# Performance work log

Measured on AMD Instinct MI355X. Metric: run time of the kernel, lower is better.

Reference implementation:

```python
"""Hybrid decoder trunk: 4 layers of parallel head-group token mixing + SwiGLU FFN.

Each layer: RMSNorm -> one combined input projection whose columns are split among
four mixers (chunked causal gMLP spatial gating, multi-scale causal pooling,
sliding-window GQA with attention sinks + shared T5 relative bias, stick-breaking
attention) -> per-mixer output RMSNorm -> concat -> one output projection -> residual;
then RMSNorm -> SwiGLU FFN -> residual. Final RMSNorm.

Input  x: (BATCH, SEQ, D_MODEL) float32. Output: (BATCH, SEQ, D_MODEL).
"""
import math
import jax, jax.numpy as jnp
from jax import lax

D_MODEL = 1024
BATCH = 16
SEQ = 2048
DEPTH = 4

HEAD_DIM = 64
N_MIXERS = 4
GROUP_WIDTH = D_MODEL // N_MIXERS
GROUP_HEADS = GROUP_WIDTH // HEAD_DIM
CHUNK = 128
POOL_WINDOWS = (2, 4, 8, 16)
POOL_GROUPS = len(POOL_WINDOWS)
POOL_GROUP_DIM = GROUP_WIDTH // POOL_GROUPS
WINDOW = 128
SWA_Q_HEADS = GROUP_HEADS
SWA_KV_HEADS = 2
SWA_GROUP = SWA_Q_HEADS // SWA_KV_HEADS
SB_HEADS = GROUP_HEADS
SB_BLOCK = 128
N_BUCKETS = 32
MAX_DISTANCE = 128
D_FF = ((8 * D_MODEL // 3 + 255) // 256) * 256
EPS = 1e-6

IN_SIZES = (GROUP_WIDTH, GROUP_WIDTH, GROUP_WIDTH,
            GROUP_WIDTH, SWA_KV_HEADS * HEAD_DIM, SWA_KV_HEADS * HEAD_DIM,
            GROUP_WIDTH, GROUP_WIDTH, GROUP_WIDTH)
D_IN = sum(IN_SIZES)


def _split_points():
    pts, acc = [], 0
    for s in IN_SIZES[:-1]:
        acc += s
        pts.append(acc)
    return pts


def _rmsnorm(x, g):
    xf = x.astype(jnp.float32)
    y = xf * lax.rsqrt(jnp.mean(xf * xf, axis=-1, keepdims=True) + EPS)
    return (y * g.astype(jnp.float32)).astype(x.dtype)


def _layernorm_noaffine(x):
    xf = x.astype(jnp.float32)
    mu = jnp.mean(xf, axis=-1, keepdims=True)
    xc = xf - mu
    y = xc * lax.rsqrt(jnp.mean(xc * xc, axis=-1, keepdims=True) + EPS)
    return y.astype(x.dtype)


def _chunked_sgu(u, v, w_s, b_s):
    """gMLP spatial gating unit inside 128-position chunks, causal.
    u, v: (B,S,GW); w_s: (H,CHUNK,CHUNK); b_s: (H,CHUNK)."""
    B, S, _ = u.shape
    nc = S // CHUNK
    u = jax.nn.gelu(u)
    v = _layernorm_noaffine(jax.nn.gelu(v).reshape(B, nc, CHUNK, GROUP_HEADS, HEAD_DIM))
    causal = jnp.tril(jnp.ones((CHUNK, CHUNK), w_s.dtype))
    w = w_s * causal[None]
    mix = jnp.einsum('hts,bnshd->bnthd', w, v) + b_s.T[None, None, :, :, None]
    return u * mix.reshape(B, S, GROUP_WIDTH)


def _multiscale_pool(p, w_pool, scale):
    """Trailing-window mean (windows 2,4,8,16 per channel group) minus the token,
    per-group linear map, per-channel scale. p: (B,S,GW)."""
    B, S, _ = p.shape
    pg = p.reshape(B, S, POOL_GROUPS, POOL_GROUP_DIM)
    csum = jnp.cumsum(pg.astype(jnp.float32), axis=1)
    csum = jnp.pad(csum, ((0, 0), (1, 0), (0, 0), (0, 0)))
    t = jnp.arange(S)[:, None]
    win = jnp.array(POOL_WINDOWS, jnp.int32)[None, :]
    start = jnp.maximum(t + 1 - win, 0)
    gidx = jnp.arange(POOL_GROUPS)[None, :]
    window_sum = csum[:, 1:] - csum[:, start, gidx]
    count = (t + 1 - start).astype(jnp.float32)
    pooled = window_sum / count[None, :, :, None]
    y = pooled.astype(p.dtype) - pg
    y = jnp.einsum('bsgc,gcd->bsgd', y, w_pool)
    return y.reshape(B, S, GROUP_WIDTH) * scale


def _t5_bucket(dist):
    """Causal T5 bucketing of distance t - s >= 0 into N_BUCKETS log-spaced buckets."""
    max_exact = N_BUCKETS // 2
    df = jnp.maximum(dist, 1).astype(jnp.float32)
    large = max_exact + (jnp.log(df / max_exact) / math.log(MAX_DISTANCE / max_exact)
                         * (N_BUCKETS - max_exact)).astype(jnp.int32)
    large = jnp.minimum(large, N_BUCKETS - 1)
    return jnp.where(dist < max_exact, dist, large)


def _swa_sink_attention(q, k, v, sinks, rel_bias):
    """Sliding-window (128) GQA with per-head sink logits and T5 bias, banded blocks.
    q: (B,S,GW); k,v: (B,S,KV*HD); sinks: (Hq,); rel_bias: (N_BUCKETS,Hq)."""
    B, S, _ = q.shape
    nb = S // WINDOW
    qb = q.reshape(B, nb, WINDOW, SWA_KV_HEADS, SWA_GROUP, HEAD_DIM)
    kb = k.reshape(B, nb, WINDOW, SWA_KV_HEADS, HEAD_DIM)
    vb = v.reshape(B, nb, WINDOW, SWA_KV_HEADS, HEAD_DIM)
    pad = ((0, 0), (1, 0), (0, 0), (0, 0), (0, 0))
    k2 = jnp.concatenate([jnp.pad(kb, pad)[:, :-1], kb], axis=2)
    v2 = jnp.concatenate([jnp.pad(vb, pad)[:, :-1], vb], axis=2)
    logits = jnp.einsum('bnqhgd,bnkhd->bnhgqk', qb, k2,
                        preferred_element_type=jnp.float32) * (HEAD_DIM ** -0.5)
    dist = (jnp.arange(WINDOW)[:, None] + WINDOW) - jnp.arange(2 * WINDOW)[None, :]
    in_window = (dist >= 0) & (dist < WINDOW)
    bias = rel_bias.astype(jnp.float32)[_t5_bucket(jnp.clip(dist, 0, WINDOW - 1))]
    bias = bias.transpose(2, 0, 1).reshape(SWA_KV_HEADS, SWA_GROUP, WINDOW, 2 * WINDOW)
    not_pad = (jnp.arange(nb)[:, None] > 0) | (jnp.arange(2 * WINDOW)[None, :] >= WINDOW)
    mask = in_window[None] & not_pad[:, None, :]
    logits = jnp.where(mask[None, :, None, None], logits + bias, -1e30)
    sink = jnp.broadcast_to(sinks.astype(jnp.float32).reshape(SWA_KV_HEADS, SWA_GROUP, 1, 1),
                            logits.shape[:-1] + (1,))
    probs = jax.nn.softmax(jnp.concatenate([logits, sink], axis=-1), axis=-1)[..., :-1]
    out = jnp.einsum('bnhgqk,bnkhd->bnqhgd', probs.astype(v.dtype), v2)
    return out.reshape(B, S, GROUP_WIDTH)


def _stick_breaking_attention(q, k, v):
    """Strictly causal stick-breaking attention, swept in 128-query blocks.
    A[t,s] = sigmoid(z_ts) * prod_{s<j<t} (1 - sigmoid(z_tj)), in log space.
    q,k,v: (B,S,GW)."""
    B, S, _ = q.shape
    nb = S // SB_BLOCK
    kh = k.reshape(B, S, SB_HEADS, HEAD_DIM)
    vh = v.reshape(B, S, SB_HEADS, HEAD_DIM)
    qb = q.reshape(B, nb, SB_BLOCK, SB_HEADS, HEAD_DIM).transpose(1, 0, 2, 3, 4)
    key_pos = jnp.arange(S)
    scale = HEAD_DIM ** -0.5

    def block(args):
        qblk, n = args
        z = jnp.einsum('bqhd,bkhd->bhqk', qblk, kh,
                       preferred_element_type=jnp.float32) * scale
        q_pos = n * SB_BLOCK + jnp.arange(SB_BLOCK)
        causal = key_pos[None, :] < q_pos[:, None]
        log_1m = jnp.where(causal, jax.nn.log_sigmoid(-z), 0.0)
        tail = lax.cumsum(log_1m, axis=3, reverse=True) - log_1m
        w = jnp.where(causal, jnp.exp(jax.nn.log_sigmoid(z) + tail), 0.0)
        return jnp.einsum('bhqk,bkhd->bqhd', w.astype(v.dtype), vh)

    out = lax.map(block, (qb, jnp.arange(nb)))
    return out.transpose(1, 0, 2, 3, 4).reshape(B, S, GROUP_WIDTH)


def setup_inputs(seed: int = 0) -> dict:
    key = jax.random.key(seed)
    ks = jax.random.split(key, 16)
    f32 = jnp.float32
    nrm = lambda k, shape, s: jax.random.normal(k, shape, f32) * s
    return {
        "x": jax.random.normal(ks[0], (BATCH, SEQ, D_MODEL), f32),
        "w_in": nrm(ks[1], (DEPTH, D_MODEL, D_IN), D_MODEL ** -0.5),
        "w_out": nrm(ks[2], (DEPTH, D_MODEL, D_MODEL), D_MODEL ** -0.5),
        "sgu_w": nrm(ks[3], (DEPTH, GROUP_HEADS, CHUNK, CHUNK), CHUNK ** -0.5),
        "sgu_b": 1.0 + nrm(ks[4], (DEPTH, GROUP_HEADS, CHUNK), 0.02),
        "pool_w": nrm(ks[5], (DEPTH, POOL_GROUPS, POOL_GROUP_DIM, POOL_GROUP_DIM), POOL_GROUP_DIM ** -0.5),
        "pool_scale": 1.0 + nrm(ks[6], (DEPTH, GROUP_WIDTH), 0.02),
        "swa_sinks": nrm(ks[7], (DEPTH, SWA_Q_HEADS), 1.0),
        "rel_bias": nrm(ks[8], (N_BUCKETS, SWA_Q_HEADS), 0.5),
        "mix_out_gain": 1.0 + nrm(ks[9], (DEPTH, D_MODEL), 0.02),
        "norm_mix": 1.0 + nrm(ks[10], (DEPTH, D_MODEL), 0.02),
        "norm_ffn": 1.0 + nrm(ks[11], (DEPTH, D_MODEL), 0.02),
        "w_gate_up": nrm(ks[12], (DEPTH, D_MODEL, 2 * D_FF), D_MODEL ** -0.5),
        "w_down": nrm(ks[13], (DEPTH, D_FF, D_MODEL), D_FF ** -0.5),
        "norm_final": 1.0 + nrm(ks[14], (D_MODEL,), 0.02),
    }


def reference(x, w_in, w_out, sgu_w, sgu_b, pool_w, pool_scale, swa_sinks, rel_bias,
              mix_out_gain, norm_mix, norm_ffn, w_gate_up, w_down, norm_final):
    B, S, _ = x.shape
    splits = _split_points()
    for l in range(DEPTH):
        h = _rmsnorm(x, norm_mix[l])
        proj = h @ w_in[l]
        a_u, a_v, b_in, c_q, c_k, c_v, d_q, d_k, d_v = jnp.split(proj, splits, axis=-1)
        y_a = _chunked_sgu(a_u, a_v, sgu_w[l], sgu_b[l])
        y_b = _multiscale_pool(b_in, pool_w[l], pool_scale[l])
        y_c = _swa_sink_attention(c_q, c_k, c_v, swa_sinks[l], rel_bias)
        y_d = _stick_breaking_attention(d_q, d_k, d_v)
        ycat = jnp.stack([y_a, y_b, y_c, y_d], axis=2)
        ycat = _rmsnorm(ycat, mix_out_gain[l].reshape(N_MIXERS, GROUP_WIDTH))
        x = x + ycat.reshape(B, S, D_MODEL) @ w_out[l]
        h = _rmsnorm(x, norm_ffn[l])
        gate, up = jnp.split(h @ w_gate_up[l], 2, axis=-1)
        x = x + (jax.nn.silu(gate) * up) @ w_down[l]
    return _rmsnorm(x, norm_final)
```

## Files before the change

### kernel.hip

```cpp
#include <hip/hip_runtime.h>
#include <hip/hip_cooperative_groups.h>
#include <cstdio>
#include <cstdint>
namespace cg = cooperative_groups;
namespace pg8 {
#define PG8_LAS __attribute__((address_space(3)))
typedef unsigned short bf16_t;
typedef short bf16x8 __attribute__((ext_vector_type(8)));
typedef float f32x4 __attribute__((ext_vector_type(4)));
typedef unsigned u32x4 __attribute__((ext_vector_type(4)));
constexpr int BM = 256, BK = 64, HALF = 128, HTB = HALF * BK * 2  , STAGE_BYTES = 8 * HTB, NXCD = 8, WGM = 8;

__host__ __device__ __forceinline__ int lds_byte(int r, int c) { const int st = (r >> 4) * 2 + (c >> 5), rr = r & 15, cc = c & 31, ob = rr * 64 + cc * 2; return st * 1024 + (ob ^ (((ob >> 9) & 1) << 5)); }
__host__ __device__ __forceinline__ void stage_rc(int b, int& R, int& C) { const int st = b / 1024, sb = b % 1024, swz = sb ^ (((sb >> 9) & 1) << 5); R = (st >> 1) * 16 + swz / 64; C = (st & 1) * 32 + (swz % 64) / 2; }
__host__ __device__ __forceinline__ int perm32(int rho) { const int n = rho >> 4, i = rho & 15; return 8 * (i >> 2) + 4 * n + (i & 3); }

struct Unit { int pm, pn; };
struct Gemm { const bf16_t* A; const bf16_t* Bt; int M, N, K; };

struct StaticOrder {
    int nM, nN, nwg, G, c;
    __host__ __device__ void init(int M, int N, int G_, int c_) { nM = M / BM; nN = N / BM; nwg = nM * nN; G = G_; c = c_; }
    __host__ __device__ bool next(int i, Unit& u) const {
        const long L = (long)i * G + c; if (L >= nwg) return false;
// ... 198 lines not shown
        float rsv[2][4];
#pragma unroll
        for (int ai = 0; ai < 2; ++ai)
#pragma unroll
            for (int m = 0; m < 4; ++m) rsv[ai][m] = rstd_of(ss, row0 + ai * HALF + m * 16);
#pragma unroll
        for (int ai = 0; ai < 2; ++ai)
#pragma unroll
            for (int m = 0; m < 4; ++m) { const int row = row0 + ai * HALF + m * 16; const float rs = rsv[ai][m]; bf16_t* rowp = O + (size_t)row * DFF + col0;
                float h[8];
#pragma unroll
                for (int n = 0; n < 2; ++n)
#pragma unroll
                    for (int e = 0; e < 4; ++e) { const float g = acc[ai][0][m][n][e] * rs, up = acc[ai][1][m][n][e] * rs; h[n * 4 + e] = g * up * __builtin_amdgcn_rcpf(1.0f + fexp(-g)); }
                u32x4 w; w.x = pk2(h[0], h[1]); w.y = pk2(h[2], h[3]); w.z = pk2(h[4], h[5]); w.w = pk2(h[6], h[7]);
                *(u32x4*)rowp = w;
                if (m & 1) CFENCE(); }
    }
};
struct EpiRes {
    static constexpr bool PERM = true, AFTER_DRAIN = false;
    const float* xin32; float* xout32; bf16_t* xb; float* ss; LAS float* P;
    __device__ __forceinline__ void operator()(const f32x4 (&acc)[2][2][4][2], const Unit& u, int wr, int wc, int fr, int fq) const {
        const int row0 = u.pm * BM + wr * 64 + fr, col0 = u.pn * BM + wc * 32 + 8 * fq;
#pragma unroll
        for (int ai = 0; ai < 2; ++ai)
#pragma unroll
            for (int m = 0; m < 4; ++m) { const int row = row0 + ai * HALF + m * 16; const size_t off = (size_t)row * DM + col0; float q = 0.f;
#pragma unroll
                for (int bj = 0; bj < 2; ++bj) { f32x4 r0, r1;
                    if (xin32) { r0 = *(const f32x4*)(xin32 + off + bj * HALF); r1 = *(const f32x4*)(xin32 + off + bj * HALF + 4); }
                    else { const u32x4 t = *(const u32x4*)(xb + off + bj * HALF); r0 = (f32x4){bflo(t.x), bfhi(t.x), bflo(t.y), bfhi(t.y)}; r1 = (f32x4){bflo(t.z), bfhi(t.z), bflo(t.w), bfhi(t.w)}; }
                    const f32x4 v0 = r0 + acc[ai][bj][m][0], v1 = r1 + acc[ai][bj][m][1];
                    q += ssq4(v0) + ssq4(v1);
                    if (xout32) { *(f32x4*)(xout32 + off + bj * HALF) = v0; *(f32x4*)(xout32 + off + bj * HALF + 4) = v1; }
                    else { u32x4 w; w.x = pk2(v0[0], v0[1]); w.y = pk2(v0[2], v0[3]); w.z = pk2(v1[0], v1[1]); w.w = pk2(v1[2], v1[3]); *(u32x4*)(xb + off + bj * HALF) = w; } }
                q += __shfl_xor(q, 16); q += __shfl_xor(q, 32);
                if (fq == 0) P[(ai * HALF + wr * 64 + m * 16 + fr) * 4 + wc] = q;
                if (m & 1) CFENCE(); }
        asm volatile("s_waitcnt lgkmcnt(0)" ::: "memory"); __builtin_amdgcn_s_barrier(); asm volatile("" ::: "memory");
        const int t = wr * 256 + wc * 64 + fq * 16 + fr;
        if (t < 256) { const f32x4 pp = *(const LAS f32x4*)(P + t * 4); ss[(size_t)(u.pm * BM + t) * 4 + u.pn] = (pp.x + pp.y) + (pp.z + pp.w); }
    }
};
}

__device__ __forceinline__ void transpose_item(const float* W, int K, int N, bf16_t* WT, const float* gain, int mode, LAS float* scr, int item, int lane) {
    const int nblk = N / 32, kb = item / nblk, nb = item % nblk, k0 = 64 * kb, n0 = 32 * nb;
    const int c = lane & 7;
    f32x4 g0 = {1.f, 1.f, 1.f, 1.f}, g1 = {1.f, 1.f, 1.f, 1.f};
    if (gain) { g0 = *(const f32x4*)(gain + k0 + 8 * c); g1 = *(const f32x4*)(gain + k0 + 8 * c + 4); }
    const float* src = W + (size_t)(k0 + (lane >> 5)) * N + n0 + (lane & 31);
    float v[32];
#pragma unroll
    for (int i = 0; i < 32; ++i) v[i] = __builtin_nontemporal_load(src + (size_t)(2 * i) * N);
#pragma unroll
    for (int i = 0; i < 32; ++i) scr[(2 * i + (lane >> 5)) * 33 + (lane & 31)] = v[i];
    LDSWAIT();
#pragma unroll
    for (int j = 0; j < 4; ++j) { const int n = (lane >> 3) + 8 * j, gn = n0 + n; const LAS float* s = scr + (8 * c) * 33 + n;
        float cs = 1.0f; int row = gn;
        if (mode == 1) { if ((gn >= 768 && gn < 1024) || (gn >= 1280 && gn < 1536)) cs = 0.125f; }
        if (mode == 2) { const int jj = gn < DFF ? gn : gn - DFF; row = 256 * (jj >> 7) + (jj & 127) + (gn < DFF ? 0 : 128); }
        u32x4 o; o.x = pk2(s[0 * 33] * g0[0] * cs, s[1 * 33] * g0[1] * cs); o.y = pk2(s[2 * 33] * g0[2] * cs, s[3 * 33] * g0[3] * cs); o.z = pk2(s[4 * 33] * g1[0] * cs, s[5 * 33] * g1[1] * cs); o.w = pk2(s[6 * 33] * g1[2] * cs, s[7 * 33] * g1[3] * cs);
        *(u32x4*)(WT + (size_t)row * K + k0 + 8 * c) = o; }
    LDSWAIT();
}
__device__ __forceinline__ float wave_sum(float v) {
#pragma unroll
    for (int o = 1; o < 64; o <<= 1) v += __shfl_xor(v, o);
    return v;
}

struct Params {
    const float *x, *w_in, *w_out, *sgu_w, *sgu_b, *pool_w, *pool_scale, *swa_sinks, *rel_bias, *mix_out_gain, *norm_mix, *norm_ffn, *w_gate_up, *w_down, *norm_final;
    float* out; unsigned char* ws;
};


__device__ __forceinline__ void st4(bf16_t* p, const f32x4 y) { u32x2 o; o.x = pk2(y[0], y[1]); o.y = pk2(y[2], y[3]); *(u32x2*)p = o; }
#define VMWAIT() asm volatile("s_waitcnt vmcnt(0)" ::: "memory")
typedef short v4i16_t __attribute__((ext_vector_type(4)));
__device__ __forceinline__ bf16x8 tr_frag(const LAS bf16_t* p, int rows4) {
    const v4i16_t lo = __builtin_amdgcn_ds_read_tr16_b64_v4i16((LAS v4i16_t*)p);
    const v4i16_t hi = __builtin_amdgcn_ds_read_tr16_b64_v4i16((LAS v4i16_t*)(p + rows4));
    return (bf16x8){lo[0], lo[1], lo[2], lo[3], hi[0], hi[1], hi[2], hi[3]};
}

__device__ __forceinline__ void mixer_A(LAS unsigned char* L, const bf16_t* proj, const bf16_t* sguw, const float* sgub, bf16_t* ycat, int b, int ch, int tid, int lane, int w) {
    constexpr int VS = 264;
    LAS bf16_t* VL = (LAS bf16_t*)L;
    const size_t row0 = (size_t)b * SEQ + ch * 128;
    const int c = lane & 15, q = lane >> 4, wv = tid >> 6;
    const int nks = (w >> 1) + 1;
    const size_t trow = row0 + 16 * wv + c;
    const bf16_t* wbase = sguw + (size_t)(16 * wv + c) * 128 + 8 * q;
    const bf16_t* urow = proj + trow * DIN + 4 * q;
    bf16x8 bw[4][4]; u32x2 uu[4][4]; float bias[4];
#pragma unroll
    for (int h = 0; h < 4; ++h) { bias[h] = sgub[h * 128 + 16 * wv + c];
#pragma unroll
        for (int ks = 0; ks < 4; ++ks) if (ks < nks) bw[h][ks] = *(const bf16x8*)(wbase + h * 128 * 128 + 32 * ks);
#pragma unroll
        for (int n = 0; n < 4; ++n) uu[h][n] = *(const u32x2*)(urow + h * 64 + 16 * n); }
    {
        const int tok = tid >> 2, h = tid & 3;
        const bf16_t* src = proj + (row0 + tok) * DIN + 256 + h * 64;
        float v[64]; float s = 0.f;
#pragma unroll
        for (int i = 0; i < 8; ++i) { const u32x4 t = *(const u32x4*)(src + 8 * i);
            v[8 * i + 0] = bflo(t.x); v[8 * i + 1] = bfhi(t.x); v[8 * i + 2] = bflo(t.y); v[8 * i + 3] = bfhi(t.y); v[8 * i + 4] = bflo(t.z); v[8 * i + 5] = bfhi(t.z); v[8 * i + 6] = bflo(t.w); v[8 * i + 7] = bfhi(t.w); }
#pragma unroll
        for (int i = 0; i < 64; ++i) s += v[i];
        const float mean = s * (1.0f / 64.0f); float s2 = 0.f;
#pragma unroll
        for (int i = 0; i < 64; ++i) { v[i] -= mean; s2 += v[i] * v[i]; }
        const float rstd = rsqrtf(s2 * (1.0f / 64.0f) + EPS);
        LAS bf16_t* dst = VL + tok * VS + h * 64;
#pragma unroll
        for (int i = 0; i < 8; ++i) { u32x4 o; o.x = pk2(v[8 * i + 0] * rstd, v[8 * i + 1] * rstd); o.y = pk2(v[8 * i + 2] * rstd, v[8 * i + 3] * rstd); o.z = pk2(v[8 * i + 4] * rstd, v[8 * i + 5] * rstd); o.w = pk2(v[8 * i + 6] * rstd, v[8 * i + 7] * rstd);
            *(LAS u32x4*)(dst + 8 * i) = o; }
    }
    __syncthreads();
    const LAS bf16_t* vbase = VL + (8 * q + (c >> 2)) * VS + 4 * (c & 3);
    f32x4 yv[4][4]; float ssq = 0.f;
#pragma unroll
    for (int h = 0; h < 4; ++h) {
#pragma unroll
        for (int n = 0; n < 4; ++n) yv[h][n] = (f32x4){0.f, 0.f, 0.f, 0.f};
#pragma unroll
        for (int ks = 0; ks < 4; ++ks) if (ks < nks) {
#pragma unroll
            for (int n = 0; n < 4; ++n) { const bf16x8 a = tr_frag(vbase + 32 * ks * VS + h * 64 + 16 * n, 4 * VS); yv[h][n] = MFMA16(a, bw[h][ks], yv[h][n]); }
        }
#pragma unroll
        for (int n = 0; n < 4; ++n) { const u32x2 u2 = uu[h][n];
            f32x4 y; y[0] = bflo(u2.x) * (yv[h][n][0] + bias[h]); y[1] = bfhi(u2.x) * (yv[h][n][1] + bias[h]); y[2] = bflo(u2.y) * (yv[h][n][2] + bias[h]); y[3] = bfhi(u2.y) * (yv[h][n][3] + bias[h]);
            yv[h][n] = y; ssq += ssq4(y); }
    }
    ssq += __shfl_xor(ssq, 16); ssq += __shfl_xor(ssq, 32);
    const float rs = rsqrtf(ssq * (1.0f / 256.0f) + EPS);
    bf16_t* yrow = ycat + trow * DM + 0 + 4 * q;
#pragma unroll
    for (int h = 0; h < 4; ++h)
#pragma unroll
        for (int n = 0; n < 4; ++n) st4(yrow + h * 64 + 16 * n, yv[h][n] * rs);
}

__device__ __forceinline__ void mixer_B(LAS unsigned char* L, const bf16_t* proj, const bf16_t* pwt, const float* pscale, bf16_t* ycat, int b, int ch, int tid, int lane, int w) {
    constexpr int YS = 264;
    LAS bf16_t* PL = (LAS bf16_t*)L;
    LAS bf16_t* Y = (LAS bf16_t*)(L + 76032);
    const size_t row0 = (size_t)b * SEQ + ch * 128;
    {
        u32x4 t[9];
#pragma unroll
        for (int i = 0; i < 9; ++i) { const int id = tid + 512 * i, r = id >> 5, cc = id & 31; t[i] = (u32x4){0u, 0u, 0u, 0u};
            if (id < 143 * 32 && (ch > 0 || r >= 15)) t[i] = *(const u32x4*)(proj + (row0 - 15 + r) * DIN + 512 + 8 * cc); }
#pragma unroll
        for (int i = 0; i < 9; ++i) { const int id = tid + 512 * i, r = id >> 5, cc = id & 31; if (id < 143 * 32) *(LAS u32x4*)(PL + r * YS + 8 * cc) = t[i]; }
    }
    __syncthreads();
    {
        const int tok = tid >> 2, g = tid & 3; const int win = 2 << g; const int tseq = ch * 128 + tok; const int cnt = (tseq + 1 < win) ? (tseq + 1) : win;
        const float inv = 1.0f / (float)cnt;
#pragma unroll 1
        for (int hf = 0; hf < 2; ++hf) {
            const LAS bf16_t* src = PL + (tok + 15) * YS + g * 64 + hf * 32;
            float p0[32], s[32];
#pragma unroll
            for (int i = 0; i < 4; ++i) { const u32x4 t = *(const LAS u32x4*)(src + 8 * i);
                p0[8 * i + 0] = bflo(t.x); p0[8 * i + 1] = bfhi(t.x); p0[8 * i + 2] = bflo(t.y); p0[8 * i + 3] = bfhi(t.y); p0[8 * i + 4] = bflo(t.z); p0[8 * i + 5] = bfhi(t.z); p0[8 * i + 6] = bflo(t.w); p0[8 * i + 7] = bfhi(t.w); }
#pragma unroll
            for (int i = 0; i < 32; ++i) s[i] = p0[i];
#pragma unroll 1
            for (int j = 1; j < cnt; ++j) { const LAS bf16_t* sj = src - j * YS;
#pragma unroll
                for (int i = 0; i < 4; ++i) { const u32x4 t = *(const LAS u32x4*)(sj + 8 * i);
                    s[8 * i + 0] += bflo(t.x); s[8 * i + 1] += bfhi(t.x); s[8 * i + 2] += bflo(t.y); s[8 * i + 3] += bfhi(t.y); s[8 * i + 4] += bflo(t.z); s[8 * i + 5] += bfhi(t.z); s[8 * i + 6] += bflo(t.w); s[8 * i + 7] += bfhi(t.w); } }
#pragma unroll
            for (int i = 0; i < 4; ++i) { u32x4 o; o.x = pk2(s[8 * i + 0] * inv - p0[8 * i + 0], s[8 * i + 1] * inv - p0[8 * i + 1]); o.y = pk2(s[8 * i + 2] * inv - p0[8 * i + 2], s[8 * i + 3] * inv - p0[8 * i + 3]);
                o.z = pk2(s[8 * i + 4] * inv - p0[8 * i + 4], s[8 * i + 5] * inv - p0[8 * i + 5]); o.w = pk2(s[8 * i + 6] * inv - p0[8 * i + 6], s[8 * i + 7] * inv - p0[8 * i + 7]);
                *(LAS u32x4*)(Y + tok * YS + g * 64 + hf * 32 + 8 * i) = o; }
        }
    }
    __syncthreads();
    const int c = lane & 15, q = lane >> 4, wv = tid >> 6;
    const size_t trow = row0 + 16 * wv + c; float ssq = 0.f;
    const LAS bf16_t* ybase = Y + (16 * wv + c) * YS + 8 * q;
    const bf16_t* pbase = pwt + (size_t)c * 64 + 8 * q;
    f32x4 yv[4][4];
#pragma unroll
    for (int g = 0; g < 4; ++g) {
#pragma unroll
        for (int n = 0; n < 4; ++n) yv[g][n] = (f32x4){0.f, 0.f, 0.f, 0.f};
#pragma unroll
        for (int ks = 0; ks < 2; ++ks) { const bf16x8 bfrag = *(const LAS bf16x8*)(ybase + g * 64 + 32 * ks);
#pragma unroll
            for (int n = 0; n < 4; ++n) { const bf16x8 a = *(const bf16x8*)(pbase + (g * 64 + 16 * n) * 64 + 32 * ks); yv[g][n] = MFMA16(a, bfrag, yv[g][n]); } }
#pragma unroll
        for (int n = 0; n < 4; ++n) { const f32x4 sc = *(const f32x4*)(pscale + g * 64 + 16 * n + 4 * q); yv[g][n] = yv[g][n] * sc; ssq += ssq4(yv[g][n]); }
    }
    ssq += __shfl_xor(ssq, 16); ssq += __shfl_xor(ssq, 32);
    const float rs = rsqrtf(ssq * (1.0f / 256.0f) + EPS);
    bf16_t* yrow = ycat + trow * DM + 256 + 4 * q;
#pragma unroll
    for (int g = 0; g < 4; ++g)
#pragma unroll
        for (int n = 0; n < 4; ++n) st4(yrow + g * 64 + 16 * n, yv[g][n] * rs);
}

__device__ __forceinline__ bf16x8 tr_frag_perm(const LAS bf16_t* p, int rows16) {
    const v4i16_t lo = __builtin_amdgcn_ds_read_tr16_b64_v4i16((LAS v4i16_t*)p);
    const v4i16_t hi = __builtin_amdgcn_ds_read_tr16_b64_v4i16((LAS v4i16_t*)(p + rows16));
    return (bf16x8){lo[0], lo[1], lo[2], lo[3], hi[0], hi[1], hi[2], hi[3]};
}
__device__ __forceinline__ bf16x8 pack8(const f32x4 a, const f32x4 b) { u32x4 o; o.x = pk2(a[0], a[1]); o.y = pk2(a[2], a[3]); o.z = pk2(b[0], b[1]); o.w = pk2(b[2], b[3]); return __builtin_bit_cast(bf16x8, o); }

__device__ __forceinline__ void mixer_C(LAS unsigned char* L, const bf16_t* proj, const float* sinks, const float* rel_bias, bf16_t* ycat, int b, int qb, int tid, int lane, int w) {
    constexpr int KS = 144;
    const int wv = tid >> 6;
    LAS bf16_t* KL = (LAS bf16_t*)L;
    LAS bf16_t* VL = (LAS bf16_t*)(L + 73728);
    LAS float* BT = (LAS float*)(L + 152064);
    const size_t row0 = (size_t)b * SEQ + qb * 128;
    const int c = lane & 15, q = lane >> 4;
    const size_t trow = row0 + 16 * wv + c;
    {
        const int skey = tid >> 1, shalf = tid & 1; const bool okk = (qb > 0) || (skey >= 128);
        const bf16_t* ksrc = proj + (row0 - 128 + skey) * DIN + 1024 + shalf * 64;
        u32x4 kr[8], vr[8];
#pragma unroll
        for (int i = 0; i < 8; ++i) { kr[i] = (u32x4){0u, 0u, 0u, 0u}; vr[i] = (u32x4){0u, 0u, 0u, 0u}; if (okk) { kr[i] = *(const u32x4*)(ksrc + 8 * i); vr[i] = *(const u32x4*)(ksrc + 128 + 8 * i); } }
        { const int j = tid >> 7, dist = tid & 127; int bucket = dist;
          if (dist >= 16) { const int lg = 16 + (int)(__logf((float)dist * (1.0f / 16.0f)) / 2.0794415416798357f * 16.0f); bucket = lg < 31 ? lg : 31; }
          BT[j * 128 + dist] = rel_bias[bucket * 4 + j];
          if (tid < 288) *(LAS u32x4*)(VL + 256 * KS + 8 * tid) = (u32x4){0u, 0u, 0u, 0u}; }
#pragma unroll
        for (int i = 0; i < 8; ++i) { *(LAS u32x4*)(KL + skey * KS + shalf * 64 + 8 * i) = kr[i]; *(LAS u32x4*)(VL + skey * KS + shalf * 64 + 8 * i) = vr[i]; }
    }
    bf16x8 qf[4][2];
#pragma unroll
    for (int j = 0; j < 4; ++j)
#pragma unroll
        for (int ks = 0; ks < 2; ++ks) qf[j][ks] = *(const bf16x8*)(proj + trow * DIN + 768 + j * 64 + 32 * ks + 8 * q);
    __syncthreads();
    const LAS bf16_t* kbase = KL + (16 * wv + c) * KS + 8 * q;
    const LAS bf16_t* vbase = VL + (16 * wv + 4 * q + (c >> 2)) * KS + 4 * (c & 3);
    f32x4 yv[4][4]; float ssq = 0.f;
#pragma unroll
    for (int j = 0; j < 4; ++j) { const int kvh = j >> 1;
        f32x4 z[9];
#pragma unroll
        for (int kti = 0; kti < 9; ++kti) { z[kti] = (f32x4){0.f, 0.f, 0.f, 0.f};
#pragma unroll
            for (int ks = 0; ks < 2; ++ks) { const bf16x8 a = *(const LAS bf16x8*)(kbase + 16 * kti * KS + kvh * 64 + 32 * ks); z[kti] = MFMA16(a, qf[j][ks], z[kti]); } }
        const float sink = sinks[j]; const LAS float* bt = BT + j * 128;
        int zz; asm volatile("v_mov_b32 %0, 0" : "=v"(zz));
        const int cz = c + zz; const int klo = (qb > 0) ? (cz + 1) : max(cz + 1, 128 - 16 * w), khi = cz + 128;
        float mx = sink;
#pragma unroll
        for (int kti = 0; kti < 9; ++kti)
#pragma unroll
            for (int r = 0; r < 4; ++r) { const int kl = 16 * kti + 4 * q + r; const int dist = 128 + cz - kl; const bool valid = (unsigned)(kl - klo) <= (unsigned)(khi - klo);
                const float bb = bt[dist & 127]; const float v = valid ? (z[kti][r] + bb) : -1e30f; z[kti][r] = v; mx = fmaxf(mx, v); }
        mx = fmaxf(mx, __shfl_xor(mx, 16)); mx = fmaxf(mx, __shfl_xor(mx, 32));
        float sum = 0.f;
#pragma unroll
        for (int kti = 0; kti < 9; ++kti)
#pragma unroll
            for (int r = 0; r < 4; ++r) { const float p = (z[kti][r] > -1e29f) ? fexp(z[kti][r] - mx) : 0.f; z[kti][r] = p; sum += p; }
        sum += __shfl_xor(sum, 16); sum += __shfl_xor(sum, 32);
        const float inv = 1.0f / (sum + fexp(sink - mx));
#pragma unroll
        for (int n = 0; n < 4; ++n) yv[j][n] = (f32x4){0.f, 0.f, 0.f, 0.f};
#pragma unroll
        for (int ks = 0; ks < 5; ++ks) { const f32x4 zero4 = {0.f, 0.f, 0.f, 0.f};
            const bf16x8 bfrag = pack8(z[2 * ks] * inv, (ks < 4) ? (z[(ks < 4) ? 2 * ks + 1 : 0] * inv) : zero4);
#pragma unroll
            for (int n = 0; n < 4; ++n) { const bf16x8 a = tr_frag_perm(vbase + 32 * ks * KS + kvh * 64 + 16 * n, 16 * KS); yv[j][n] = MFMA16(a, bfrag, yv[j][n]); } }
#pragma unroll
        for (int n = 0; n < 4; ++n) ssq += ssq4(yv[j][n]);
    }
    ssq += __shfl_xor(ssq, 16); ssq += __shfl_xor(ssq, 32);
    const float rs = rsqrtf(ssq * (1.0f / 256.0f) + EPS);
    bf16_t* yrow = ycat + trow * DM + 512 + 4 * q;
#pragma unroll
    for (int j = 0; j < 4; ++j)
#pragma unroll
        for (int n = 0; n < 4; ++n) st4(yrow + j * 64 + 16 * n, yv[j][n] * rs);
}

#ifndef D_CUT
#define D_CUT 2.0e-9f
#endif
__device__ __forceinline__ void mixer_D(LAS unsigned char* L, const bf16_t* proj, bf16_t* ycat, int b, int qb64, int tid, int lane, int w) {
    constexpr int KS = 272;
    constexpr int TILE = 64 * KS;
    const int wv = tid >> 6;
    LAS bf16_t* KL = (LAS bf16_t*)L;
    LAS bf16_t* VL = (LAS bf16_t*)(L + 69632);
    LAS float* RED = (LAS float*)(L + 139264);
    volatile LAS unsigned* FLG = (volatile LAS unsigned*)(L + 139776);
    const int rg = wv & 3, hp = wv >> 2, c = lane & 15, q = lane >> 4;
    const size_t seq0 = (size_t)b * SEQ; const size_t trow = seq0 + qb64 * 64 + 16 * rg + c;
    const int skey = tid >> 3, spart = tid & 7;
    const bf16_t* ksrc0 = proj + (seq0 + skey) * DIN + 1536 + spart * 32;
    LAS bf16_t* kdst = KL + skey * KS + spart * 32;
    LAS bf16_t* vdst = VL + skey * KS + spart * 32;
    u32x4 kr[4], vr[4];
    { const bf16_t* ksrc = ksrc0 + (size_t)qb64 * 64 * DIN;
#pragma unroll
        for (int i = 0; i < 4; ++i) { kr[i] = *(const u32x4*)(ksrc + 8 * i); vr[i] = *(const u32x4*)(ksrc + 256 + 8 * i); } }
    bf16x8 qf[2][2];
#pragma unroll
    for (int hh = 0; hh < 2; ++hh)
#pragma unroll
        for (int ks = 0; ks < 2; ++ks) qf[hh][ks] = *(const bf16x8*)(proj + trow * DIN + 1280 + (2 * hp + hh) * 64 + 32 * ks + 8 * q);
    f32x4 acc[2][4];
#pragma unroll
    for (int hh = 0; hh < 2; ++hh)
#pragma unroll
        for (int n = 0; n < 4; ++n) acc[hh][n] = (f32x4){0.f, 0.f, 0.f, 0.f};
    float rem[2] = {1.f, 1.f};
    const int qloc = 16 * rg + c;
    const LAS bf16_t* kbase = KL + c * KS + hp * 128 + 8 * q;
    const LAS bf16_t* vbase = VL + (4 * q + (c >> 2)) * KS + hp * 128 + 4 * (c & 3);
    if (tid < 3) FLG[tid] = 0u;
#pragma unroll
    for (int i = 0; i < 4; ++i) { *(LAS u32x4*)(kdst + 8 * i) = kr[i]; *(LAS u32x4*)(vdst + 8 * i) = vr[i]; }
    if (qb64 > 0) { const bf16_t* ksrc = ksrc0 + (size_t)(qb64 - 1) * 64 * DIN;
#pragma unroll
        for (int i = 0; i < 4; ++i) { kr[i] = *(const u32x4*)(ksrc + 8 * i); vr[i] = *(const u32x4*)(ksrc + 256 + 8 * i); } }
    int it = 0, fprev = 2, fcur = 0, fnext = 1;
#pragma unroll 1
    for (int kt = qb64; kt >= 0; --kt, ++it) {
        __syncthreads();
        if (it > 0 && FLG[fprev] == 0u) break;
        const int bo = (it & 1) * TILE, bn = ((it + 1) & 1) * TILE;
        if (kt > 0) {
#pragma unroll
            for (int i = 0; i < 4; ++i) { *(LAS u32x4*)(kdst + bn + 8 * i) = kr[i]; *(LAS u32x4*)(vdst + bn + 8 * i) = vr[i]; }
            if (kt > 1) { const bf16_t* ksrc = ksrc0 + (size_t)(kt - 2) * 64 * DIN;
#pragma unroll
                for (int i = 0; i < 4; ++i) { kr[i] = *(const u32x4*)(ksrc + 8 * i); vr[i] = *(const u32x4*)(ksrc + 256 + 8 * i); } }
        }
        if (tid == 0) FLG[fnext] = 0u;
        const bool diag = (kt == qb64);
#pragma unroll
        for (int hh = 0; hh < 2; ++hh) {
            f32x4 z[4];
#pragma unroll
            for (int kti = 0; kti < 4; ++kti) { z[kti] = (f32x4){0.f, 0.f, 0.f, 0.f};
#pragma unroll
                for (int ks = 0; ks < 2; ++ks) { const bf16x8 a = *(const LAS bf16x8*)(kbase + bo + 16 * kti * KS + hh * 64 + 32 * ks); z[kti] = MFMA16(a, qf[hh][ks], z[kti]); } }
            f32x4 ex[4]; float G[4];
            if (diag) {
#pragma unroll
                for (int kti = 0; kti < 4; ++kti) { float run = 1.f;
#pragma unroll
                    for (int r = 3; r >= 0; --r) { const bool valid = (16 * kti + 4 * q + r < qloc);
                        const float u = fexp(fminf(z[kti][r], 80.f)); const float om = __builtin_amdgcn_rcpf(1.0f + u);
                        z[kti][r] = valid ? u * om : 0.f; ex[kti][r] = run; run *= valid ? om : 1.f; }
                    G[kti] = run; }
            } else {
#pragma unroll
                for (int kti = 0; kti < 4; ++kti) { float run = 1.f;
#pragma unroll
                    for (int r = 3; r >= 0; --r) { const float u = fexp(fminf(z[kti][r], 80.f)); const float om = __builtin_amdgcn_rcpf(1.0f + u);
                        z[kti][r] = u * om; ex[kti][r] = run; run *= om; }
                    G[kti] = run; }
            }
            float E[4], Tk[4];
#pragma unroll
            for (int kti = 0; kti < 4; ++kti) { const float bq = __shfl_xor(G[kti], 16); const float ps = G[kti] * bq; const float c2 = __shfl_xor(ps, 32);
                E[kti] = ((q & 1) ? 1.f : bq) * ((q < 2) ? c2 : 1.f); Tk[kti] = ps * c2; }
            const float U2 = Tk[3], U1 = U2 * Tk[2], U0 = U1 * Tk[1];
            const float cb = rem[hh];
            const float base[4] = {cb * U0 * E[0], cb * U1 * E[1], cb * U2 * E[2], cb * E[3]};
            rem[hh] = cb * U0 * Tk[0];
#pragma unroll
            for (int kti = 0; kti < 4; ++kti)
#pragma unroll
                for (int r = 0; r < 4; ++r) z[kti][r] = z[kti][r] * (base[kti] * ex[kti][r]);
#pragma unroll
            for (int ks = 0; ks < 2; ++ks) { const bf16x8 bfrag = pack8(z[2 * ks], z[2 * ks + 1]);
#pragma unroll
                for (int n = 0; n < 4; ++n) { const bf16x8 a = tr_frag_perm(vbase + bo + 32 * ks * KS + hh * 64 + 16 * n, 16 * KS); acc[hh][n] = MFMA16(a, bfrag, acc[hh][n]); } }
        }
        if (__builtin_amdgcn_ballot_w64(fmaxf(rem[0], rem[1]) > D_CUT) != 0ull) { if (lane == 0) FLG[fcur] = 1u; }
        { const int t = fprev; fprev = fcur; fcur = fnext; fnext = t; }
    }
    float ssq = 0.f;
#pragma unroll
    for (int hh = 0; hh < 2; ++hh)
#pragma unroll
        for (int n = 0; n < 4; ++n) ssq += ssq4(acc[hh][n]);
    ssq += __shfl_xor(ssq, 16); ssq += __shfl_xor(ssq, 32);
    __syncthreads();
    if (q == 0) RED[(16 * rg + c) * 2 + hp] = ssq;
    __syncthreads();
    const float tot = RED[(16 * rg + c) * 2 + 0] + RED[(16 * rg + c) * 2 + 1];
    const float rs = rsqrtf(tot * (1.0f / 256.0f) + EPS);
    bf16_t* yrow = ycat + trow * DM + 768 + hp * 128 + 4 * q;
#pragma unroll
    for (int hh = 0; hh < 2; ++hh)
#pragma unroll
        for (int n = 0; n < 4; ++n) st4(yrow + hh * 64 + 16 * n, acc[hh][n] * rs);
}

#define XB_TMO      128
#define XB_XCNT(j)  (256  + 64 * (j))
#define XB_XSUB(j)  (1280 + 64 * (j))
#define XB_XGEN(j)  (2304 + 64 * (j))
#define XB_TOP      3328
#define XB_TOPGEN   3392
#define XCD_BAR_WORDS 3456
#define XB_SPIN_CAP (1u << 18)

__device__ __forceinline__ unsigned xb_ld(unsigned* p)              { return __hip_atomic_load(p, __ATOMIC_RELAXED, __HIP_MEMORY_SCOPE_AGENT); }
__device__ __forceinline__ unsigned xb_add(unsigned* p, unsigned v) { return __hip_atomic_fetch_add(p, v, __ATOMIC_RELAXED, __HIP_MEMORY_SCOPE_AGENT); }
__device__ __forceinline__ unsigned xb_xcc_id() { return (unsigned)__builtin_amdgcn_s_getreg((3 << 11) | 20) & 0xFu; }
#define XB_SPIN(cond, bar) do { unsigned _sp = 0; while (cond) { __builtin_amdgcn_s_sleep(1); \
    if ((++_sp & 255u) == 0u) { if (xb_ld(&(bar)[XB_TMO])) break; if (_sp > XB_SPIN_CAP) { atomicAdd(&(bar)[XB_TMO], 1u); break; } } } } while (0)

struct XcdBarrier {
    unsigned* bar; unsigned x;
    volatile LAS unsigned* st;
};

__device__ __forceinline__ XcdBarrier xcd_barrier_post(unsigned* bar, volatile LAS unsigned* st) {
    XcdBarrier b; b.bar = bar; b.x = xb_xcc_id(); b.st = st;
    if (threadIdx.x == 0) (void)xb_add(&bar[XB_XCNT(b.x)], 1u);
    return b;
}
__device__ __forceinline__ void xcd_barrier_complete(unsigned* bar, unsigned x, unsigned& nloc, unsigned& nx) {
    const unsigned G = gridDim.x * gridDim.y * gridDim.z;
    unsigned sum, cnt, mine, sp = 0u;
    for (;;) {
        sum = 0u; cnt = 0u; mine = 0u;
#pragma unroll
        for (unsigned j = 0; j < 16; ++j) { const unsigned c = xb_ld(&bar[XB_XCNT(j)]); sum += c; cnt += (c > 0u) ? 1u : 0u; mine = (j == x) ? c : mine; }
        if (sum == G) break;
        __builtin_amdgcn_s_sleep(1);
        if ((++sp & 255u) == 0u) { if (xb_ld(&bar[XB_TMO])) break; if (sp > XB_SPIN_CAP) { atomicAdd(&bar[XB_TMO], 1u); break; } }
    }
    nloc = mine > 0u ? mine : 1u; nx = cnt > 0u ? cnt : 1u;
}

__device__ __forceinline__ void xcd_barrier(const XcdBarrier& b) {
    asm volatile("s_waitcnt vmcnt(0)" ::: "memory");
    __syncthreads();
    if (threadIdx.x == 0) {
        unsigned* bar = b.bar;
        __builtin_amdgcn_s_waitcnt(0);
        unsigned nloc = b.st[0], nx = b.st[1];
        if (nloc == 0u) { xcd_barrier_complete(bar, b.x, nloc, nx); b.st[0] = nloc; b.st[1] = nx; }
        const unsigned old = xb_add(&bar[XB_XSUB(b.x)], 1u);
        const unsigned gen = old / nloc;
        if (old + 1u == (gen + 1u) * nloc) {
            __builtin_amdgcn_fence(__ATOMIC_RELEASE, "agent");
            asm volatile("s_waitcnt vmcnt(0)" ::: "memory");
            const unsigned og = xb_add(&bar[XB_TOP], 1u);
            const unsigned tg = og / nx;
            if (og + 1u == (tg + 1u) * nx) xb_add(&bar[XB_TOPGEN], 1u);
            else XB_SPIN(xb_ld(&bar[XB_TOPGEN]) == tg, bar);
            __builtin_amdgcn_fence(__ATOMIC_ACQUIRE, "agent");
            xb_add(&bar[XB_XGEN(b.x)], 1u);
            asm volatile("s_waitcnt vmcnt(0)" ::: "memory");
        } else {
            XB_SPIN(xb_ld(&bar[XB_XGEN(b.x)]) == gen, bar);
            __builtin_amdgcn_fence(__ATOMIC_ACQUIRE, "agent");
            asm volatile("s_waitcnt vmcnt(0)" ::: "memory");
        }
    }
    __syncthreads();
}

#ifndef REP_SYNC
#define REP_SYNC 1
#endif
#define GSYNC() do { for (int _r = 0; _r < REP_SYNC; ++_r) xcd_barrier(xbar); } while (0)
__global__ void __launch_bounds__(NTHR, 2) fwd_megakernel(Params p) {
    extern __shared__ __attribute__((aligned(16))) unsigned char lds[];
    cg::grid_group grid = cg::this_grid();
    LAS unsigned char* L = (LAS unsigned char*)lds;
    const int tid = threadIdx.x, lane = tid & 63, wave = __builtin_amdgcn_readfirstlane(tid >> 6);
    const int G = gridDim.x, bx = blockIdx.x;
    unsigned char* ws = p.ws;
    bf16_t* Win_t = (bf16_t*)(ws + WS_WIN); bf16_t* Wout_t = (bf16_t*)(ws + WS_WOUT); bf16_t* Wgu_t = (bf16_t*)(ws + WS_WGU); bf16_t* Wdn_t = (bf16_t*)(ws + WS_WDN);
    bf16_t* SGUW = (bf16_t*)(ws + WS_SGUW); bf16_t* PWT = (bf16_t*)(ws + WS_PWT); float* SSQ = (float*)(ws + WS_SS);
    bf16_t* XB = (bf16_t*)(ws + WS_XB); bf16_t* PROJ = (bf16_t*)(ws + WS_PROJ); bf16_t* YCAT = (bf16_t*)(ws + WS_YCAT); bf16_t* HID = (bf16_t*)(ws + WS_HID);

    volatile LAS unsigned* xst = (volatile LAS unsigned*)(L + LDS_BYTES - 16);
    if (tid < 4) xst[tid] = 0u;
    unsigned* barw = (unsigned*)(ws + WS_BAR);
    if (bx == 0) for (int i = tid; i < XCD_BAR_WORDS; i += NTHR) __hip_atomic_store(barw + i, 0u, __ATOMIC_RELAXED, __HIP_MEMORY_SCOPE_AGENT);
#ifndef REP_P0
#define REP_P0 1
#endif
    for (int rep0 = 0; rep0 < REP_P0; ++rep0) {
        LAS float* scr = (LAS float*)(L + wave * 16384);
        const int gw = bx * 8 + wave, NGW = G * 8;
        constexpr int I_IN = (DM / 64) * (DIN / 32), I_OUT = (DM / 64) * (DM / 32), I_GU = (DM / 64) * (2 * DFF / 32), I_DN = (DFF / 64) * (DM / 32), I_L = I_IN + I_OUT + I_GU + I_DN;
        for (int it = gw; it < DEPTH * I_L; it += NGW) {
            const int l = it / I_L; int r = it % I_L;
            if (r < I_IN) { transpose_item(p.w_in + (size_t)l * DM * DIN, DM, DIN, Win_t + (size_t)l * DIN * DM, p.norm_mix + l * DM, 1, scr, r, lane); continue; } r -= I_IN;
            if (r < I_OUT) { transpose_item(p.w_out + (size_t)l * DM * DM, DM, DM, Wout_t + (size_t)l * DM * DM, p.mix_out_gain + l * DM, 0, scr, r, lane); continue; } r -= I_OUT;
            if (r < I_GU) { transpose_item(p.w_gate_up + (size_t)l * DM * 2 * DFF, DM, 2 * DFF, Wgu_t + (size_t)l * 2 * DFF * DM, p.norm_ffn + l * DM, 2, scr, r, lane); continue; } r -= I_GU;
            transpose_item(p.w_down + (size_t)l * DFF * DM, DFF, DM, Wdn_t + (size_t)l * DM * DFF, nullptr, 0, scr, r, lane);
        }
        for (int m = 2 * gw; m < M; m += 2 * NGW) {
            const f32x4* xr = (const f32x4*)(p.x + (size_t)m * DM) + lane; u32x2* o8 = (u32x2*)(XB + (size_t)m * DM) + lane; f32x4 v[2][4];
#pragma unroll
            for (int r = 0; r < 2; ++r)
#pragma unroll
                for (int j = 0; j < 4; ++j) v[r][j] = __builtin_nontemporal_load(xr + r * 256 + 64 * j);
#pragma unroll
            for (int r = 0; r < 2; ++r) { float s = 0.f;
#pragma unroll
                for (int j = 0; j < 4; ++j) { const f32x4 t = v[r][j]; s += ssq4(t); u32x2 o; o.x = pk2(t.x, t.y); o.y = pk2(t.z, t.w); o8[r * 256 + 64 * j] = o; }
                s = wave_sum(s);
                if (lane < 4) SSQ[(size_t)(m + r) * 4 + lane] = (lane == 0) ? s : 0.f; }
        }
        const int gt = bx * NTHR + tid, NGT = G * NTHR;
        for (int e = gt; e < DEPTH * 4 * 128 * 128 / 8; e += NGT) { const int s0 = (e & 15) * 8, t = (e >> 4) & 127; const float* src = p.sgu_w + (size_t)e * 8;
            const f32x4 a = *(const f32x4*)src, bq = *(const f32x4*)(src + 4); float v[8] = {a.x, a.y, a.z, a.w, bq.x, bq.y, bq.z, bq.w};
#pragma unroll
            for (int i = 0; i < 8; ++i) v[i] = (s0 + i <= t) ? v[i] : 0.f;
            u32x4 o; o.x = pk2(v[0], v[1]); o.y = pk2(v[2], v[3]); o.z = pk2(v[4], v[5]); o.w = pk2(v[6], v[7]); *(u32x4*)(SGUW + (size_t)e * 8) = o; }
        for (int e = gt; e < DEPTH * 4 * 64 * 64; e += NGT) { const int cc = e & 63, d = (e >> 6) & 63, lg = e >> 12; PWT[e] = f2bf(p.pool_w[((size_t)lg * 64 + cc) * 64 + d]); }
    }
    grid.sync();
    const XcdBarrier xbar = xcd_barrier_post(barw, xst);

    for (int l = 0; l < DEPTH; ++l) {
#ifndef REP_P1
#define REP_P1 1
#endif
#ifndef NO_P1
        for (int rep = 0; rep < REP_P1; ++rep) { int zk; asm volatile("s_mov_b32 %0, 0" : "=s"(zk)); pg8::Gemm g{XB, Win_t + (size_t)l * DIN * DM, M, DIN, DM + zk}; pg8::StaticOrder S; S.init(M, DIN, G + zk, bx); pg8::EpiIn E{PROJ, SSQ};
          pg8::gemm_phase<pg8::EpiIn, pg8::StaticOrder, true, true>(L, g, S, E, zk); }
#endif
        GSYNC();
#ifndef REP_MIX
// ... 86 lines not shown
```

Baseline: 3.536 ms.

## Sliding-window pooling, hoist pool weight loads, deepen stick-breaking K/V prefetch

The multiscale pooling mixer now computes each window sum as a running sliding sum per column slice, adding the new row and subtracting the one leaving the window, instead of re-summing the whole window for every token. The pool projection weight fragments are loaded into registers before the staging barrier, so their global latency overlaps the pooling work. The stick-breaking attention loop is unrolled by two with two register sets for K/V, giving a prefetch depth of two tiles ahead. This raises register pressure, which risks lower occupancy, and the running sum changes floating-point rounding order slightly.

Result: faster. 3.458 ms (-2.2%).

```diff
diff --git a/kernel.hip b/kernel.hip
--- a/kernel.hip
+++ b/kernel.hip
@@ -374,6 +374,15 @@
     LAS bf16_t* PL = (LAS bf16_t*)L;
     LAS bf16_t* Y = (LAS bf16_t*)(L + 76032);
     const size_t row0 = (size_t)b * SEQ + ch * 128;
+    const int c = lane & 15, q = lane >> 4, wv = tid >> 6;
+    const bf16_t* pbase = pwt + (size_t)c * 64 + 8 * q;
+    bf16x8 pw[4][4][2];
+#pragma unroll
+    for (int g = 0; g < 4; ++g)
+#pragma unroll
+        for (int n = 0; n < 4; ++n)
+#pragma unroll
+            for (int ks = 0; ks < 2; ++ks) pw[g][n][ks] = *(const bf16x8*)(pbase + (g * 64 + 16 * n) * 64 + 32 * ks);
     {
         u32x4 t[9];
 #pragma unroll
@@ -384,33 +393,26 @@
     }
     __syncthreads();
     {
-        const int tok = tid >> 2, g = tid & 3; const int win = 2 << g; const int tseq = ch * 128 + tok; const int cnt = (tseq + 1 < win) ? (tseq + 1) : win;
-        const float inv = 1.0f / (float)cnt;
+        const int cc = tid & 31, t0 = (tid >> 5) * 8; const int win = 2 << (cc >> 3);
+        const LAS bf16_t* col = PL + 15 * YS + 8 * cc;
+        float S[8];
+#pragma unroll
+        for (int e = 0; e < 8; ++e) S[e] = 0.f;
 #pragma unroll 1
-        for (int hf = 0; hf < 2; ++hf) {
-            const LAS bf16_t* src = PL + (tok + 15) * YS + g * 64 + hf * 32;
-            float p0[32], s[32];
-#pragma unroll
-            for (int i = 0; i < 4; ++i) { const u32x4 t = *(const LAS u32x4*)(src + 8 * i);
-                p0[8 * i + 0] = bflo(t.x); p0[8 * i + 1] = bfhi(t.x); p0[8 * i + 2] = bflo(t.y); p0[8 * i + 3] = bfhi(t.y); p0[8 * i + 4] = bflo(t.z); p0[8 * i + 5] = bfhi(t.z); p0[8 * i + 6] = bflo(t.w); p0[8 * i + 7] = bfhi(t.w); }
-#pragma unroll
-            for (int i = 0; i < 32; ++i) s[i] = p0[i];
-#pragma unroll 1
-            for (int j = 1; j < cnt; ++j) { const LAS bf16_t* sj = src - j * YS;
-#pragma unroll
-                for (int i = 0; i < 4; ++i) { const u32x4 t = *(const LAS u32x4*)(sj + 8 * i);
-                    s[8 * i + 0] += bflo(t.x); s[8 * i + 1] += bfhi(t.x); s[8 * i + 2] += bflo(t.y); s[8 * i + 3] += bfhi(t.y); s[8 * i + 4] += bflo(t.z); s[8 * i + 5] += bfhi(t.z); s[8 * i + 6] += bflo(t.w); s[8 * i + 7] += bfhi(t.w); } }
-#pragma unroll
-            for (int i = 0; i < 4; ++i) { u32x4 o; o.x = pk2(s[8 * i + 0] * inv - p0[8 * i + 0], s[8 * i + 1] * inv - p0[8 * i + 1]); o.y = pk2(s[8 * i + 2] * inv - p0[8 * i + 2], s[8 * i + 3] * inv - p0[8 * i + 3]);
-                o.z = pk2(s[8 * i + 4] * inv - p0[8 * i + 4], s[8 * i + 5] * inv - p0[8 * i + 5]); o.w = pk2(s[8 * i + 6] * inv - p0[8 * i + 6], s[8 * i + 7] * inv - p0[8 * i + 7]);
-                *(LAS u32x4*)(Y + tok * YS + g * 64 + hf * 32 + 8 * i) = o; }
-        }
+        for (int j = 0; j < win; ++j) { const u32x4 t = *(const LAS u32x4*)(col + (t0 - j) * YS);
+            S[0] += bflo(t.x); S[1] += bfhi(t.x); S[2] += bflo(t.y); S[3] += bfhi(t.y); S[4] += bflo(t.z); S[5] += bfhi(t.z); S[6] += bflo(t.w); S[7] += bfhi(t.w); }
+#pragma unroll
+        for (int i = 0; i < 8; ++i) { const int t = t0 + i; const u32x4 pt = *(const LAS u32x4*)(col + t * YS);
+            const float p0 = bflo(pt.x), p1 = bfhi(pt.x), p2 = bflo(pt.y), p3 = bfhi(pt.y), p4 = bflo(pt.z), p5 = bfhi(pt.z), p6 = bflo(pt.w), p7 = bfhi(pt.w);
+            if (i > 0) { const u32x4 po = *(const LAS u32x4*)(col + (t - win) * YS);
+                S[0] += p0 - bflo(po.x); S[1] += p1 - bfhi(po.x); S[2] += p2 - bflo(po.y); S[3] += p3 - bfhi(po.y); S[4] += p4 - bflo(po.z); S[5] += p5 - bfhi(po.z); S[6] += p6 - bflo(po.w); S[7] += p7 - bfhi(po.w); }
+            const int tseq = ch * 128 + t; const int cnt = (tseq + 1 < win) ? (tseq + 1) : win; const float inv = 1.0f / (float)cnt;
+            u32x4 o; o.x = pk2(S[0] * inv - p0, S[1] * inv - p1); o.y = pk2(S[2] * inv - p2, S[3] * inv - p3); o.z = pk2(S[4] * inv - p4, S[5] * inv - p5); o.w = pk2(S[6] * inv - p6, S[7] * inv - p7);
+            *(LAS u32x4*)(Y + t * YS + 8 * cc) = o; }
     }
     __syncthreads();
-    const int c = lane & 15, q = lane >> 4, wv = tid >> 6;
     const size_t trow = row0 + 16 * wv + c; float ssq = 0.f;
     const LAS bf16_t* ybase = Y + (16 * wv + c) * YS + 8 * q;
-    const bf16_t* pbase = pwt + (size_t)c * 64 + 8 * q;
     f32x4 yv[4][4];
 #pragma unroll
     for (int g = 0; g < 4; ++g) {
@@ -419,7 +421,7 @@
 #pragma unroll
         for (int ks = 0; ks < 2; ++ks) { const bf16x8 bfrag = *(const LAS bf16x8*)(ybase + g * 64 + 32 * ks);
 #pragma unroll
-            for (int n = 0; n < 4; ++n) { const bf16x8 a = *(const bf16x8*)(pbase + (g * 64 + 16 * n) * 64 + 32 * ks); yv[g][n] = MFMA16(a, bfrag, yv[g][n]); } }
+            for (int n = 0; n < 4; ++n) yv[g][n] = MFMA16(pw[g][n][ks], bfrag, yv[g][n]); }
 #pragma unroll
         for (int n = 0; n < 4; ++n) { const f32x4 sc = *(const f32x4*)(pscale + g * 64 + 16 * n + 4 * q); yv[g][n] = yv[g][n] * sc; ssq += ssq4(yv[g][n]); }
     }
@@ -551,68 +553,81 @@
     if (tid < 3) FLG[tid] = 0u;
 #pragma unroll
     for (int i = 0; i < 4; ++i) { *(LAS u32x4*)(kdst + 8 * i) = kr[i]; *(LAS u32x4*)(vdst + 8 * i) = vr[i]; }
+    u32x4 kr2[4], vr2[4];
     if (qb64 > 0) { const bf16_t* ksrc = ksrc0 + (size_t)(qb64 - 1) * 64 * DIN;
 #pragma unroll
         for (int i = 0; i < 4; ++i) { kr[i] = *(const u32x4*)(ksrc + 8 * i); vr[i] = *(const u32x4*)(ksrc + 256 + 8 * i); } }
+    if (qb64 > 1) { const bf16_t* ksrc = ksrc0 + (size_t)(qb64 - 2) * 64 * DIN;
+#pragma unroll
+        for (int i = 0; i < 4; ++i) { kr2[i] = *(const u32x4*)(ksrc + 8 * i); vr2[i] = *(const u32x4*)(ksrc + 256 + 8 * i); } }
+    else {
+#pragma unroll
+        for (int i = 0; i < 4; ++i) { kr2[i] = (u32x4){0u, 0u, 0u, 0u}; vr2[i] = (u32x4){0u, 0u, 0u, 0u}; } }
+#define D_STEP(KW, VW) \
+        __syncthreads(); \
+        if (it > 0 && FLG[fprev] == 0u) break; \
+        const int bo = (it & 1) * TILE, bn = ((it + 1) & 1) * TILE; \
+        if (kt > 0) { \
+            _Pragma("unroll") \
+            for (int i = 0; i < 4; ++i) { *(LAS u32x4*)(kdst + bn + 8 * i) = KW[i]; *(LAS u32x4*)(vdst + bn + 8 * i) = VW[i]; } \
+            if (kt > 2) { const bf16_t* ksrc = ksrc0 + (size_t)(kt - 3) * 64 * DIN; \
+                _Pragma("unroll") \
+                for (int i = 0; i < 4; ++i) { KW[i] = *(const u32x4*)(ksrc + 8 * i); VW[i] = *(const u32x4*)(ksrc + 256 + 8 * i); } } \
+        } \
+        if (tid == 0) FLG[fnext] = 0u; \
+        const bool diag = (kt == qb64); \
+_Pragma("unroll") \
+        for (int hh = 0; hh < 2; ++hh) { \
+            f32x4 z[4]; \
+_Pragma("unroll") \
+            for (int kti = 0; kti < 4; ++kti) { z[kti] = (f32x4){0.f, 0.f, 0.f, 0.f}; \
+_Pragma("unroll") \
+                for (int ks = 0; ks < 2; ++ks) { const bf16x8 a = *(const LAS bf16x8*)(kbase + bo + 16 * kti * KS + hh * 64 + 32 * ks); z[kti] = MFMA16(a, qf[hh][ks], z[kti]); } } \
+            f32x4 ex[4]; float G[4]; \
+            if (diag) { \
+_Pragma("unroll") \
+                for (int kti = 0; kti < 4; ++kti) { float run = 1.f; \
+_Pragma("unroll") \
+                    for (int r = 3; r >= 0; --r) { const bool valid = (16 * kti + 4 * q + r < qloc); \
+                        const float u = fexp(fminf(z[kti][r], 80.f)); const float om = __builtin_amdgcn_rcpf(1.0f + u); \
+                        z[kti][r] = valid ? u * om : 0.f; ex[kti][r] = run; run *= valid ? om : 1.f; } \
+                    G[kti] = run; } \
+            } else { \
+_Pragma("unroll") \
+                for (int kti = 0; kti < 4; ++kti) { float run = 1.f; \
+_Pragma("unroll") \
+                    for (int r = 3; r >= 0; --r) { const float u = fexp(fminf(z[kti][r], 80.f)); const float om = __builtin_amdgcn_rcpf(1.0f + u); \
+                        z[kti][r] = u * om; ex[kti][r] = run; run *= om; } \
+                    G[kti] = run; } \
+            } \
+            float E[4], Tk[4]; \
+_Pragma("unroll") \
+            for (int kti = 0; kti < 4; ++kti) { const float bq = __shfl_xor(G[kti], 16); const float ps = G[kti] * bq; const float c2 = __shfl_xor(ps, 32); \
+                E[kti] = ((q & 1) ? 1.f : bq) * ((q < 2) ? c2 : 1.f); Tk[kti] = ps * c2; } \
+            const float U2 = Tk[3], U1 = U2 * Tk[2], U0 = U1 * Tk[1]; \
+            const float cb = rem[hh]; \
+            const float base[4] = {cb * U0 * E[0], cb * U1 * E[1], cb * U2 * E[2], cb * E[3]}; \
+            rem[hh] = cb * U0 * Tk[0]; \
+_Pragma("unroll") \
+            for (int kti = 0; kti < 4; ++kti) \
+_Pragma("unroll") \
+                for (int r = 0; r < 4; ++r) z[kti][r] = z[kti][r] * (base[kti] * ex[kti][r]); \
+_Pragma("unroll") \
+            for (int ks = 0; ks < 2; ++ks) { const bf16x8 bfrag = pack8(z[2 * ks], z[2 * ks + 1]); \
+_Pragma("unroll") \
+                for (int n = 0; n < 4; ++n) { const bf16x8 a = tr_frag_perm(vbase + bo + 32 * ks * KS + hh * 64 + 16 * n, 16 * KS); acc[hh][n] = MFMA16(a, bfrag, acc[hh][n]); } } \
+        } \
+        if (__builtin_amdgcn_ballot_w64(fmaxf(rem[0], rem[1]) > D_CUT) != 0ull) { if (lane == 0) FLG[fcur] = 1u; } \
+        { const int t = fprev; fprev = fcur; fcur = fnext; fnext = t; }
     int it = 0, fprev = 2, fcur = 0, fnext = 1;
 #pragma unroll 1
     for (int kt = qb64; kt >= 0; --kt, ++it) {
-        __syncthreads();
-        if (it > 0 && FLG[fprev] == 0u) break;
-        const int bo = (it & 1) * TILE, bn = ((it + 1) & 1) * TILE;
-        if (kt > 0) {
-#pragma unroll
-            for (int i = 0; i < 4; ++i) { *(LAS u32x4*)(kdst + bn + 8 * i) = kr[i]; *(LAS u32x4*)(vdst + bn + 8 * i) = vr[i]; }
-            if (kt > 1) { const bf16_t* ksrc = ksrc0 + (size_t)(kt - 2) * 64 * DIN;
-#pragma unroll
-                for (int i = 0; i < 4; ++i) { kr[i] = *(const u32x4*)(ksrc + 8 * i); vr[i] = *(const u32x4*)(ksrc + 256 + 8 * i); } }
-        }
-        if (tid == 0) FLG[fnext] = 0u;
-        const bool diag = (kt == qb64);
-#pragma unroll
-        for (int hh = 0; hh < 2; ++hh) {
-            f32x4 z[4];
-#pragma unroll
-            for (int kti = 0; kti < 4; ++kti) { z[kti] = (f32x4){0.f, 0.f, 0.f, 0.f};
-#pragma unroll
-                for (int ks = 0; ks < 2; ++ks) { const bf16x8 a = *(const LAS bf16x8*)(kbase + bo + 16 * kti * KS + hh * 64 + 32 * ks); z[kti] = MFMA16(a, qf[hh][ks], z[kti]); } }
-            f32x4 ex[4]; float G[4];
-            if (diag) {
-#pragma unroll
-                for (int kti = 0; kti < 4; ++kti) { float run = 1.f;
-#pragma unroll
-                    for (int r = 3; r >= 0; --r) { const bool valid = (16 * kti + 4 * q + r < qloc);
-                        const float u = fexp(fminf(z[kti][r], 80.f)); const float om = __builtin_amdgcn_rcpf(1.0f + u);
-                        z[kti][r] = valid ? u * om : 0.f; ex[kti][r] = run; run *= valid ? om : 1.f; }
-                    G[kti] = run; }
-            } else {
-#pragma unroll
-                for (int kti = 0; kti < 4; ++kti) { float run = 1.f;
-#pragma unroll
-                    for (int r = 3; r >= 0; --r) { const float u = fexp(fminf(z[kti][r], 80.f)); const float om = __builtin_amdgcn_rcpf(1.0f + u);
-                        z[kti][r] = u * om; ex[kti][r] = run; run *= om; }
-                    G[kti] = run; }
-            }
-            float E[4], Tk[4];
-#pragma unroll
-            for (int kti = 0; kti < 4; ++kti) { const float bq = __shfl_xor(G[kti], 16); const float ps = G[kti] * bq; const float c2 = __shfl_xor(ps, 32);
-                E[kti] = ((q & 1) ? 1.f : bq) * ((q < 2) ? c2 : 1.f); Tk[kti] = ps * c2; }
-            const float U2 = Tk[3], U1 = U2 * Tk[2], U0 = U1 * Tk[1];
-            const float cb = rem[hh];
-            const float base[4] = {cb * U0 * E[0], cb * U1 * E[1], cb * U2 * E[2], cb * E[3]};
-            rem[hh] = cb * U0 * Tk[0];
-#pragma unroll
-            for (int kti = 0; kti < 4; ++kti)
-#pragma unroll
-                for (int r = 0; r < 4; ++r) z[kti][r] = z[kti][r] * (base[kti] * ex[kti][r]);
-#pragma unroll
-            for (int ks = 0; ks < 2; ++ks) { const bf16x8 bfrag = pack8(z[2 * ks], z[2 * ks + 1]);
-#pragma unroll
-                for (int n = 0; n < 4; ++n) { const bf16x8 a = tr_frag_perm(vbase + bo + 32 * ks * KS + hh * 64 + 16 * n, 16 * KS); acc[hh][n] = MFMA16(a, bfrag, acc[hh][n]); } }
-        }
-        if (__builtin_amdgcn_ballot_w64(fmaxf(rem[0], rem[1]) > D_CUT) != 0ull) { if (lane == 0) FLG[fcur] = 1u; }
-        { const int t = fprev; fprev = fcur; fcur = fnext; fnext = t; }
-    }
+        { D_STEP(kr, vr) }
+        if (kt == 0) break;
+        --kt; ++it;
+        { D_STEP(kr2, vr2) }
+    }
+#undef D_STEP
     float ssq = 0.f;
 #pragma unroll
     for (int hh = 0; hh < 2; ++hh)
```
